# Optimization experiments

Hardware: AMD Instinct MI355X
Metric: run time of the kernel (lower is better)

Reference implementation:

```python
"""One layer of a hybrid diffusion / flow-matching backbone, run for two request groups with shared weights.

Trunk layer (pre-RMSNorm, adaLN modulation, plain residual adds):
  h = RMSNorm(x) * (1 + scale1) + shift1
  x = x + gate1 * W_o( sigmoid(za) * GQA_attn(h) + sigmoid(zr) * HGRN2_bidir(h) )
  h = RMSNorm(x) * (1 + scale2) + shift2
  x = x + gate2 * ConvFFN(h)
with one combined input projection feeding both token mixers and both merge gates.
Context tokens are modulated by c_ctx and read only context; latent tokens are modulated by c,
attend in one softmax to all latent keys (2-D axial rotary) plus all cached context keys, and
start each HGRN2 direction scan from that direction's final context state.

Inputs:
  x_prompt   (BATCH, SEQ, D_MODEL)            context tokens of new requests
  x_sample   (DEC_BATCH, DEC_SEQ, D_MODEL)    noisy latent tokens (grid width GRID_W)
  c          (DEC_BATCH, D_MODEL)             conditioning vector of the denoising requests
  cache_k    (DEC_BATCH, DEPTH, PAST_LEN, N_KV_HEADS, HEAD_DIM)  normalised context keys
  cache_v    (DEC_BATCH, DEPTH, PAST_LEN, N_KV_HEADS, HEAD_DIM)  context values
  state_hgrn (DEC_BATCH, DEPTH, 2, R_HEADS, R_DK, R_DV)          final context HGRN2 state [fwd, bwd]
  c_ctx (D_MODEL,) and the layer weights.
Outputs (tuple):
  y_prompt       (BATCH, SEQ, D_MODEL)
  y_sample       (DEC_BATCH, DEC_SEQ, D_MODEL)
  new_cache_k    (BATCH, DEPTH, SEQ, N_KV_HEADS, HEAD_DIM)
  new_cache_v    (BATCH, DEPTH, SEQ, N_KV_HEADS, HEAD_DIM)
  new_state_hgrn (BATCH, DEPTH, 2, R_HEADS, R_DK, R_DV)
"""
import jax, jax.numpy as jnp
from jax import lax
import numpy as np

D_MODEL = 1024
BATCH = 16
SEQ = 256
DEPTH = 1
DEC_BATCH = 8
DEC_SEQ = 2048
PAST_LEN = 512

GRID_W = 64
HEAD_DIM = 64
N_HEADS = D_MODEL // HEAD_DIM
N_KV_HEADS = N_HEADS // 4
KV_GROUP = N_HEADS // N_KV_HEADS
ROPE_THETA = 10000.0
Q_BLOCK = 128
R_DK = 128
R_HEADS = D_MODEL // R_DK
R_DV = D_MODEL // R_HEADS
CHUNK = 64
D_FF = 2816
EPS = 1e-6
ATT_W = N_HEADS * HEAD_DIM
KV_W = N_KV_HEADS * HEAD_DIM
REC_K = R_HEADS * R_DK
REC_V = R_HEADS * R_DV
IN_WIDTHS = (ATT_W, KV_W, KV_W, REC_K, REC_K, REC_K, REC_V, REC_V, D_MODEL, D_MODEL)
IN_W = sum(IN_WIDTHS)
IN_SPLITS = tuple(int(s) for s in np.cumsum(IN_WIDTHS)[:-1])


def rmsnorm(x, gain):
    xf = x.astype(jnp.float32)
    y = xf * lax.rsqrt(jnp.mean(xf * xf, axis=-1, keepdims=True) + EPS)
    return (y * gain.astype(jnp.float32)).astype(x.dtype)


def axial_angles(n_tokens):
    rows = n_tokens // GRID_W
    row = jnp.repeat(jnp.arange(rows, dtype=jnp.float32), GRID_W)
    col = jnp.tile(jnp.arange(GRID_W, dtype=jnp.float32), rows)
    half = HEAD_DIM // 2
    inv_freq = 1.0 / (ROPE_THETA ** (jnp.arange(0, half, 2, dtype=jnp.float32) / half))
    return row[:, None] * inv_freq, col[:, None] * inv_freq


def _rotate(xa, ang):
    x1, x2 = jnp.split(xa, 2, axis=-1)
    cos = jnp.cos(ang)[None, :, None, :]
    sin = jnp.sin(ang)[None, :, None, :]
    return jnp.concatenate([x1 * cos - x2 * sin, x1 * sin + x2 * cos], axis=-1)


def apply_axial_rope(x, ang_row, ang_col):
    xf = x.astype(jnp.float32)
    half = HEAD_DIM // 2
    return jnp.concatenate([_rotate(xf[..., :half], ang_row), _rotate(xf[..., half:], ang_col)], axis=-1).astype(x.dtype)


def block_attention(q, k, v):
    B, Lq = q.shape[0], q.shape[1]
    nb = Lq // Q_BLOCK
    qb = q.reshape(B, nb, Q_BLOCK, N_KV_HEADS, KV_GROUP, HEAD_DIM).transpose(1, 0, 2, 3, 4, 5)
    kf = k.astype(jnp.float32)
    vf = v.astype(jnp.float32)
    scale = HEAD_DIM ** -0.5

    def one_block(qblk):
        s = jnp.einsum("bqkgd,bskd->bkgqs", qblk.astype(jnp.float32), kf) * scale
        p = jax.nn.softmax(s, axis=-1)
        return jnp.einsum("bkgqs,bskd->bqkgd", p, vf)

    o = lax.map(one_block, qb)
    return o.transpose(1, 0, 2, 3, 4, 5).reshape(B, Lq, ATT_W).astype(q.dtype)


def chunk_recurrence(q, k, v, g, s0):
    B, L, H, _ = q.shape
    DV = v.shape[-1]
    nc = L // CHUNK

    def to_chunks(a):
        return a.reshape(B, nc, CHUNK, H, a.shape[-1]).transpose(1, 0, 3, 2, 4)

    causal = jnp.tril(jnp.ones((CHUNK, CHUNK), jnp.float32))

    def step(S, inp):
        qc, kc, vc, gc = inp
        b = jnp.cumsum(gc, axis=2)
        b_last = b[:, :, -1:, :]
        q_dec = qc * jnp.exp(b)
        k_dec = kc * jnp.exp(-b)
        scores = jnp.einsum("bhtk,bhsk->bhts", q_dec, k_dec) * causal
        o = jnp.einsum("bhts,bhsv->bhtv", scores, vc) + jnp.einsum("bhtk,bhkv->bhtv", q_dec, S)
        S_new = jnp.exp(b_last[:, :, 0, :])[..., None] * S + jnp.einsum("bhsk,bhsv->bhkv", kc * jnp.exp(b_last - b), vc)
        return S_new, o

    S_fin, o = lax.scan(step, s0.astype(jnp.float32), (to_chunks(q), to_chunks(k), to_chunks(v), to_chunks(g)))
    return o.transpose(1, 0, 3, 2, 4).reshape(B, L, H, DV), S_fin


def token_mixer(h, w_in, w_o, q_gain, k_gain, r_gain, lb, ang_row, ang_col, ctx_k, ctx_v, s0_fwd, s0_bwd):
    B, L, _ = h.shape
    f32 = jnp.float32
    aq, ak, av, rq, rf_fwd, rf_bwd, ri, rg, za, zr = jnp.split(h @ w_in, IN_SPLITS, axis=-1)
    q = rmsnorm(aq.reshape(B, L, N_HEADS, HEAD_DIM), q_gain)
    k = rmsnorm(ak.reshape(B, L, N_KV_HEADS, HEAD_DIM), k_gain)
    v = av.reshape(B, L, N_KV_HEADS, HEAD_DIM)
    if ctx_k is None:
        k_all, v_all = k, v
    else:
        q = apply_axial_rope(q, ang_row, ang_col)
        k = apply_axial_rope(k, ang_row, ang_col)
        k_all = jnp.concatenate([k, ctx_k.astype(k.dtype)], axis=1)
        v_all = jnp.concatenate([v, ctx_v.astype(v.dtype)], axis=1)
    attn = block_attention(q, k_all, v_all)
    rqf = jax.nn.silu(rq.astype(f32)).reshape(B, L, R_HEADS, R_DK) * (R_DK ** -0.5)
    rif = ri.astype(f32).reshape(B, L, R_HEADS, R_DV)

    def gates(zf, lb_d):
        f = lb_d + (1.0 - lb_d) * jax.nn.sigmoid(zf.astype(f32).reshape(B, L, R_HEADS, R_DK))
        return 1.0 - f, jnp.log(f)

    k_f, g_f = gates(rf_fwd, lb[0])
    k_b, g_b = gates(rf_bwd, lb[1])
    if s0_fwd is None:
        s0_fwd = jnp.zeros((B, R_HEADS, R_DK, R_DV), f32)
        s0_bwd = jnp.zeros((B, R_HEADS, R_DK, R_DV), f32)
    o_f, S_f = chunk_recurrence(rqf, k_f, rif, g_f, s0_fwd)
    o_b, S_b = chunk_recurrence(rqf[:, ::-1], k_b[:, ::-1], rif[:, ::-1], g_b[:, ::-1], s0_bwd)
    o_rec = rmsnorm(o_f + o_b[:, ::-1], r_gain) * jax.nn.silu(rg.astype(f32)).reshape(B, L, R_HEADS, R_DV)
    rec = o_rec.reshape(B, L, REC_V).astype(h.dtype)
    merged = jax.nn.sigmoid(za) * attn + jax.nn.sigmoid(zr) * rec
    return merged @ w_o, k, v, S_f, S_b


def conv_ffn(h, w_up, conv_w, conv_b, w_down):
    u = h @ w_up
    up = jnp.pad(u, ((0, 0), (1, 1), (0, 0)))
    u = up[:, :-2] * conv_w[0] + up[:, 1:-1] * conv_w[1] + up[:, 2:] * conv_w[2] + conv_b
    a, b = jnp.split(u, 2, axis=-1)
    return (jax.nn.silu(a) * b) @ w_down


def adaln(cond, w, b):
    mod = (jax.nn.silu(cond) @ w + b).reshape(cond.shape[0], 6, D_MODEL)
    return tuple(mod[:, i][:, None, :] for i in range(6))


def setup_inputs(seed: int = 0) -> dict:
    key = jax.random.key(seed)
    ks = jax.random.split(key, 24)
    d = D_MODEL

    def nrm(k, shape, s):
        return jax.random.normal(k, shape, jnp.float32) * s

    return {
        "x_prompt": nrm(ks[0], (BATCH, SEQ, d), 1.0),
        "x_sample": nrm(ks[1], (DEC_BATCH, DEC_SEQ, d), 1.0),
        "c": nrm(ks[2], (DEC_BATCH, d), 1.0),
        "cache_k": nrm(ks[3], (DEC_BATCH, DEPTH, PAST_LEN, N_KV_HEADS, HEAD_DIM), 1.0),
        "cache_v": nrm(ks[4], (DEC_BATCH, DEPTH, PAST_LEN, N_KV_HEADS, HEAD_DIM), 1.0),
        "state_hgrn": nrm(ks[5], (DEC_BATCH, DEPTH, 2, R_HEADS, R_DK, R_DV), 0.5),
        "c_ctx": nrm(ks[6], (d,), 1.0),
        "ada_w": nrm(ks[7], (DEPTH, d, 6 * d), 0.5 * d ** -0.5),
        "ada_b": nrm(ks[8], (DEPTH, 6 * d), 0.02),
        "norm1": 1.0 + nrm(ks[9], (DEPTH, d), 0.02),
        "norm2": 1.0 + nrm(ks[10], (DEPTH, d), 0.02),
        "w_in": nrm(ks[11], (DEPTH, d, IN_W), d ** -0.5),
        "q_norm": 1.0 + nrm(ks[12], (DEPTH, HEAD_DIM), 0.02),
        "k_norm": 1.0 + nrm(ks[13], (DEPTH, HEAD_DIM), 0.02),
        "hgrn_lb_logits": nrm(ks[14], (2, DEPTH + 1, REC_K), 0.1),
        "hgrn_norm": 1.0 + nrm(ks[15], (DEPTH, R_DV), 0.02),
        "w_o": nrm(ks[16], (DEPTH, d, d), d ** -0.5),
        "w_up": nrm(ks[17], (DEPTH, d, 2 * D_FF), d ** -0.5),
        "conv_w": nrm(ks[18], (DEPTH, 3, 2 * D_FF), 3 ** -0.5),
        "conv_b": nrm(ks[19], (DEPTH, 2 * D_FF), 0.02),
        "w_down": nrm(ks[20], (DEPTH, D_FF, d), D_FF ** -0.5),
        "final_norm": 1.0 + nrm(ks[21], (d,), 0.02),
    }


def reference(x_prompt, x_sample, c, cache_k, cache_v, state_hgrn, c_ctx, ada_w, ada_b, norm1, norm2,
              w_in, q_norm, k_norm, hgrn_lb_logits, hgrn_norm, w_o, w_up, conv_w, conv_b, w_down, final_norm):
    lb_all = jnp.cumsum(jax.nn.softmax(hgrn_lb_logits.astype(jnp.float32), axis=1), axis=1)
    ang_row, ang_col = axial_angles(x_sample.shape[1])
    xp, xs = x_prompt, x_sample
    new_k, new_v, new_s = [], [], []
    for l in range(DEPTH):
        lb = lb_all[:, l].reshape(2, R_HEADS, R_DK)
        sh1, sc1, g1, sh2, sc2, g2 = adaln(c_ctx[None, :], ada_w[l], ada_b[l])
        h = rmsnorm(xp, norm1[l]) * (1.0 + sc1) + sh1
        out, k_c, v_c, s_f, s_b = token_mixer(h, w_in[l], w_o[l], q_norm[l], k_norm[l], hgrn_norm[l], lb,
                                              None, None, None, None, None, None)
        xp = xp + g1 * out
        h = rmsnorm(xp, norm2[l]) * (1.0 + sc2) + sh2
        xp = xp + g2 * conv_ffn(h, w_up[l], conv_w[l], conv_b[l], w_down[l])
        new_k.append(k_c)
        new_v.append(v_c)
        new_s.append(jnp.stack([s_f, s_b], axis=1).astype(xp.dtype))
        sh1, sc1, g1, sh2, sc2, g2 = adaln(c, ada_w[l], ada_b[l])
        h = rmsnorm(xs, norm1[l]) * (1.0 + sc1) + sh1
        out, _, _, _, _ = token_mixer(h, w_in[l], w_o[l], q_norm[l], k_norm[l], hgrn_norm[l], lb,
                                      ang_row, ang_col, cache_k[:, l], cache_v[:, l],
                                      state_hgrn[:, l, 0], state_hgrn[:, l, 1])
        xs = xs + g1 * out
        h = rmsnorm(xs, norm2[l]) * (1.0 + sc2) + sh2
        xs = xs + g2 * conv_ffn(h, w_up[l], conv_w[l], conv_b[l], w_down[l])
    y_prompt = rmsnorm(xp, final_norm)
    y_sample = rmsnorm(xs, final_norm)
    new_cache_k = jnp.stack(new_k, axis=1)
    new_cache_v = jnp.stack(new_v, axis=1)
    new_state_hgrn = jnp.stack(new_s, axis=1)
    return (y_prompt, y_sample, new_cache_k, new_cache_v, new_state_hgrn)
```

## Files before the change

kernel.hip:

```cpp
#include <hip/hip_runtime.h>
#include <hip/hip_cooperative_groups.h>
#include <hip/hip_bf16.h>
#include <cstdio>
#include <cstdint>
#include <cmath>
namespace cg = cooperative_groups;

constexpr int DM = 1024, NPR = 4096  , MTOT = 20480, MH = 10240  ;
constexpr int INW = 8704, DFF = 2816, UPW = 5632;
constexpr int KVP = 256;
constexpr float EPS = 1e-6f;
constexpr float QSCALE = 0.125f * 1.4426950408889634f;

#define GAS __attribute__((address_space(1)))
#define LAS __attribute__((address_space(3)))
typedef unsigned short bf16_t;
typedef float f32x2 __attribute__((ext_vector_type(2)));
typedef unsigned u32x2 __attribute__((ext_vector_type(2)));
typedef float f32x16 __attribute__((ext_vector_type(16)));

__device__ __forceinline__ float bf2f(unsigned short h) { return __uint_as_float(((unsigned)h) << 16); }
__device__ __forceinline__ float bflo(unsigned w) { return __uint_as_float(w << 16); }
__device__ __forceinline__ float bfhi(unsigned w) { return __uint_as_float(w & 0xffff0000u); }
__device__ __forceinline__ float fsigmoid(float x) { return __builtin_amdgcn_rcpf(1.0f + __expf(-x)); }
// ... 509 lines not shown
    VRD(3); SBAR(); GAPA(C0=__builtin_amdgcn_mfma_f32_32x32x16_bf16(kf[6],qr[3],C0,0,0,0),   P1[10],P1[11],P1[12],P1[13], pw3[0]=PKW(P1,8), pw3[1]=PKW(P1,10), pw3); \
    VRD(7); SBAR(); GAPA(C1=__builtin_amdgcn_mfma_f32_32x32x16_bf16(kf[7],qr[3],C1,0,0,0),   P1[14],P1[15],0.f,0.f,       pw3[2]=PKW(P1,12),pw3[3]=PKW(P1,14), pw3); \
    l_reg+=sacc; \
    if(GK){DMA_K((t)+3,sl_cur);} if(GV){DMA_V((t)+1,sl_next);} \
    CMASK(C0,C1,t); \
    { float a=MX3(C0[0],C0[1],C1[0]),b=MX3(C0[2],C0[3],C1[1]); a=MX3(a,C1[2],C1[3]); \
      _Pragma("unroll") for(int r=4;r<16;r+=4){a=MX3(a,C0[r],C0[r+1]);b=MX3(b,C0[r+2],C0[r+3]);a=MX3(a,C1[r],C1[r+1]);b=MX3(b,C1[r+2],C1[r+3]);} \
      float rm=__builtin_fmaxf(a,b); { auto rr=__builtin_amdgcn_permlane32_swap(__float_as_uint(rm),__float_as_uint(rm),false,false); rm=__builtin_fmaxf(__uint_as_float(rr[0]),__uint_as_float(rr[1])); } \
      resc=false; \
      if(__builtin_expect(__any(rm>(float)THRL),0)){ const float dl=__builtin_fmaxf(rm,0.f); mhat+=dl; \
        _Pragma("unroll") for(int r=0;r<16;++r){C0[r]-=dl;C1[r]-=dl;} \
        _Pragma("unroll") for(int r=0;r<16;++r)negm[r]=-mhat; asm volatile("":"+v"(negm)); \
        const float f=__builtin_amdgcn_exp2f(-dl); l_reg*=f; if(hi==0)wsf[r32]=f; resc=true; } } \
    SBAR(); \
    GAPB(o[0]=__builtin_amdgcn_mfma_f32_32x32x16_bf16(PAF(0),VFR(0),o[0],0,0,0), C0,0); \
    GAPB(o[1]=__builtin_amdgcn_mfma_f32_32x32x16_bf16(PAF(0),VFR(4),o[1],0,0,0), C0,4); \
    KRD(GL,0); GAPB(o[0]=__builtin_amdgcn_mfma_f32_32x32x16_bf16(PAF(1),VFR(1),o[0],0,0,0), C0,8); \
    KRD(GL,1); GAPB(o[1]=__builtin_amdgcn_mfma_f32_32x32x16_bf16(PAF(1),VFR(5),o[1],0,0,0), C0,12); \
    KRD(GL,2); GAPB(o[0]=__builtin_amdgcn_mfma_f32_32x32x16_bf16(PAF(2),VFR(2),o[0],0,0,0), C1,0); \
    KRD(GL,3); GAPB(o[1]=__builtin_amdgcn_mfma_f32_32x32x16_bf16(PAF(2),VFR(6),o[1],0,0,0), C1,4); \
    GAPB(o[0]=__builtin_amdgcn_mfma_f32_32x32x16_bf16(PAF(3),VFR(3),o[0],0,0,0), C1,8); \
    GAPB(o[1]=__builtin_amdgcn_mfma_f32_32x32x16_bf16(PAF(3),VFR(7),o[1],0,0,0), C1,12); \
    }while(0)
  int t=1;
  for(;t+5<NT;t+=2){
    STEP(pB0,pB1,pA0,pA1,t,true,true,true);     WAIT_BAR(2); RESC(); ROT();
    STEP(pA0,pA1,pB0,pB1,t+1,true,true,true);   WAIT_BAR(2); RESC(); ROT();
  }
  #define ENDW(tt) do{ if((tt)+3<NT){WAIT_BAR(2);} else if((tt)+2<NT){WAIT_BAR(1);} else {WAIT_BAR(0);} }while(0)
  for(;t+1<NT;t+=2){
    STEP(pB0,pB1,pA0,pA1,t,(t+3<NT),(t+1<NT),(t+1<NT));       ENDW(t);   RESC(); ROT();
    STEP(pA0,pA1,pB0,pB1,t+1,(t+4<NT),(t+2<NT),(t+2<NT));     ENDW(t+1); RESC(); ROT();
  }
  STEP(pB0,pB1,pA0,pA1,NT-1,false,false,false); RESC();
  { float sacc=pB0[0]+pB0[1]; _Pragma("unroll") for(int r=2;r<16;++r)sacc+=pB0[r]; _Pragma("unroll") for(int r=0;r<16;++r)sacc+=pB1[r]; l_reg+=sacc;
    pw0=(u32x4){PKW(pB0,0),PKW(pB0,2),PKW(pB0,4),PKW(pB0,6)};pw1=(u32x4){PKW(pB0,8),PKW(pB0,10),PKW(pB0,12),PKW(pB0,14)};pw2=(u32x4){PKW(pB1,0),PKW(pB1,2),PKW(pB1,4),PKW(pB1,6)};pw3=(u32x4){PKW(pB1,8),PKW(pB1,10),PKW(pB1,12),PKW(pB1,14)};
    SBAR(); pv(o,vb0+sl_cur,PAF(0),PAF(1),PAF(2),PAF(3)); }
  #undef PKW
  #undef PAF
  #undef VFR
  #undef PIN
  #undef MX3
  #undef GAPA
  #undef GAPB
  #undef EX
  #undef VRD
  #undef KRD
  #undef STEP
  #undef ENDW
  {auto rr=__builtin_amdgcn_permlane32_swap(__float_as_uint(l_reg),__float_as_uint(l_reg),false,false);l_reg=__uint_as_float(rr[0])+__uint_as_float(rr[1]);}
  if(hi==0)wsf[32+r32]=l_reg;asm volatile("s_waitcnt lgkmcnt(0)":::"memory");
  float rli[16];
  #pragma unroll
  for(int r=0;r<16;++r)rli[r]=__builtin_amdgcn_rcpf(wsf[32+crow(r,hi)]);
  bf16*Ow=Ou+(long)(wid*QBLK)*DM;
  { bf16*stg=(bf16*)(shm+LDS_OST)+wid*2048;
    #pragma unroll
    for(int r=0;r<16;++r){const int orow=crow(r,hi);
      #pragma unroll
      for(int d0=0;d0<2;++d0)stg[orow*64+d0*32+r32]=__float2bfloat16(o[d0][r]*rli[r]);}
    asm volatile("s_waitcnt lgkmcnt(0)":::"memory");
    #pragma unroll
    for(int i=0;i<4;++i){const int row=i*8+(lane>>3),ch=lane&7; const u32x4 v=*(const u32x4*)(stg+row*64+ch*8); if(wr_)ATTN_STORE16(Ow+(long)row*DM+ch*8,v);} }
  asm volatile("s_waitcnt lgkmcnt(0)\n\ts_barrier":::"memory");
  #undef DMA_K
  #undef DMA_V
  #undef CMASK
  #undef START
  #undef RESC
  #undef ROT
}
constexpr int ATTN_LDS_BYTES=LDS_BYTES;
#undef SBAR
#undef WAIT_BAR
}

#ifndef MK_SINGLE
#define MK_SINGLE 1
#endif
constexpr int NWAVES = 8, NTHR = 512;
constexpr size_t MiB = 1u << 20;
constexpr size_t WS_CTL = 0, WS_BAR = 8192, WS_MOD = 32768, WS_ROWSS = 262144, CTL_ZERO_BYTES = 262144 + 20480 * 4, WS_SHW = 1024 * 1024, WS_GAM = 1280 * 1024, WS_ROPE = 512 * 1024, WS_LBT = 528 * 1024, WS_MODB = 768 * 1024;
constexpr size_t WS_WIN = 2 * MiB, WS_WO = 19 * MiB, WS_WUP = 21 * MiB, WS_WDN = 32 * MiB;
constexpr size_t WS_H = 38 * MiB, WS_Q = 58 * MiB, WS_ZA = 78 * MiB, WS_RQ = 98 * MiB, WS_GF = 118 * MiB, WS_GB = 138 * MiB, WS_RI = 158 * MiB, WS_PP = 178 * MiB, WS_K = 198 * MiB, WS_V = 205 * MiB;
constexpr size_t WS_U = 58 * MiB, WS_ACT = 168 * MiB, WS_H2 = 223 * MiB, WS_END = 243 * MiB;
constexpr int RING_BYTES = 131072, LDS_BYTES = 147456;
constexpr int N_PHASES = 21;

typedef unsigned v4u __attribute__((ext_vector_type(4)));
#define LDS_WAIT() asm volatile("s_waitcnt lgkmcnt(0)" ::: "memory")
__device__ __forceinline__ unsigned f2bf(float f) { unsigned u = __builtin_bit_cast(unsigned, f); return (u + 0x7fffu + ((u >> 16) & 1u)) >> 16; }
__device__ __forceinline__ unsigned pk2(float lo, float hi) { return pg8::cvt_pk_bf16(lo, hi); }

#define RLX_AGENT __ATOMIC_RELAXED, __HIP_MEMORY_SCOPE_AGENT
#define XB_TMO      128
#define XB_XCNT(j)  (256  + 64 * (j))
#define XB_XSUB(j)  (1280 + 64 * (j))
#define XB_XGEN(j)  (2304 + 64 * (j))
#define XB_TOP      3328
#define XB_TOPGEN   3392
#define XCD_BAR_WORDS 3456
#define XB_SPIN_CAP (1u << 18)

__device__ __forceinline__ unsigned xb_ld(unsigned* p)              { return __hip_atomic_load(p, __ATOMIC_RELAXED, __HIP_MEMORY_SCOPE_AGENT); }
__device__ __forceinline__ unsigned xb_add(unsigned* p, unsigned v) { return __hip_atomic_fetch_add(p, v, __ATOMIC_RELAXED, __HIP_MEMORY_SCOPE_AGENT); }
__device__ __forceinline__ unsigned xb_xcc_id() { return (unsigned)__builtin_amdgcn_s_getreg((3 << 11) | 20) & 0xFu; }
#define XB_SPIN(cond, bar) do { unsigned _sp = 0; while (cond) { __builtin_amdgcn_s_sleep(1); \
    if ((++_sp & 255u) == 0u) { if (xb_ld(&(bar)[XB_TMO])) break; if (_sp > XB_SPIN_CAP) { atomicAdd(&(bar)[XB_TMO], 1u); break; } } } } while (0)

struct XcdBarrier {
    unsigned* bar; unsigned x;
    volatile LAS unsigned* st;
};

__device__ __forceinline__ XcdBarrier xcd_barrier_post(unsigned* bar, volatile LAS unsigned* st) {
    XcdBarrier b; b.bar = bar; b.x = xb_xcc_id(); b.st = st;
    if (threadIdx.x == 0) (void)xb_add(&bar[XB_XCNT(b.x)], 1u);
    return b;
}
__device__ __forceinline__ void xcd_barrier_complete(unsigned* bar, unsigned x, unsigned& nloc, unsigned& nx) {
    const unsigned G = gridDim.x * gridDim.y * gridDim.z;
    unsigned sum, cnt, mine, sp = 0u;
    for (;;) {
        sum = 0u; cnt = 0u; mine = 0u;
#pragma unroll
        for (unsigned j = 0; j < 16; ++j) { const unsigned c = xb_ld(&bar[XB_XCNT(j)]); sum += c; cnt += (c > 0u) ? 1u : 0u; mine = (j == x) ? c : mine; }
        if (sum == G) break;
        __builtin_amdgcn_s_sleep(1);
        if ((++sp & 255u) == 0u) { if (xb_ld(&bar[XB_TMO])) break; if (sp > XB_SPIN_CAP) { atomicAdd(&bar[XB_TMO], 1u); break; } }
    }
    nloc = mine > 0u ? mine : 1u; nx = cnt > 0u ? cnt : 1u;
}

__device__ __forceinline__ void xcd_barrier(const XcdBarrier& b) {
    asm volatile("s_waitcnt vmcnt(0)" ::: "memory");
    __syncthreads();
    if (threadIdx.x == 0) {
        unsigned* bar = b.bar;
        __builtin_amdgcn_s_waitcnt(0);
        unsigned nloc = b.st[0], nx = b.st[1];
        if (nloc == 0u) { xcd_barrier_complete(bar, b.x, nloc, nx); b.st[0] = nloc; b.st[1] = nx; }
        const unsigned old = xb_add(&bar[XB_XSUB(b.x)], 1u);
        const unsigned gen = old / nloc;
        if (old + 1u == (gen + 1u) * nloc) {
            __builtin_amdgcn_fence(__ATOMIC_RELEASE, "agent");
            asm volatile("s_waitcnt vmcnt(0)" ::: "memory");
            const unsigned og = xb_add(&bar[XB_TOP], 1u);
            const unsigned tg = og / nx;
            if (og + 1u == (tg + 1u) * nx) xb_add(&bar[XB_TOPGEN], 1u);
            else XB_SPIN(xb_ld(&bar[XB_TOPGEN]) == tg, bar);
            __builtin_amdgcn_fence(__ATOMIC_ACQUIRE, "agent");
            xb_add(&bar[XB_XGEN(b.x)], 1u);
            asm volatile("s_waitcnt vmcnt(0)" ::: "memory");
        } else {
            XB_SPIN(xb_ld(&bar[XB_XGEN(b.x)]) == gen, bar);
            __builtin_amdgcn_fence(__ATOMIC_ACQUIRE, "agent");
            asm volatile("s_waitcnt vmcnt(0)" ::: "memory");
        }
    }
    __syncthreads();
}

struct Args { const float* in[22]; float* out; unsigned char* ws; int ph_lo, ph_hi; };

__device__ __forceinline__ void p0_transpose_item(const float* W, int K, int N, bf16_t* WT, int prow0, int lc0, LAS float* scr, int kb, int lane) {
    const int k0 = 64 * kb;
#pragma unroll 8
    for (int i = 0; i < 32; ++i) { const int kk = 2 * i + (lane >> 5); scr[kk * 33 + (lane & 31)] = W[(size_t)(k0 + kk) * N + lc0 + (lane & 31)]; }
// ... 111 lines not shown
            const float kd0 = kk0 * __expf(-bb0), kd1 = kk1 * __expf(-bb1);
            const float kt0 = kk0 * __expf(t0 - bb0), kt1 = kk1 * __expf(t1 - bb1);
            const int ti = 8 * w + i;
            *(LAS unsigned*)(lds + R_QD + ti * 272 + lane * 4) = pk2(qd0, qd1);
            *(LAS unsigned*)(lds + R_KD + ti * 272 + lane * 4) = pk2(kd0, kd1);
            const unsigned f0 = f2bf(kt0), f1 = f2bf(kt1);
            if (i & 1) { k2a[i >> 1] |= f0 << 16; k2b[i >> 1] |= f1 << 16; va[i >> 1] |= (vk[i] & 0xffffu) << 16; vb[i >> 1] |= vk[i] & 0xffff0000u; }
            else { k2a[i >> 1] = f0; k2b[i >> 1] = f1; va[i >> 1] = vk[i] & 0xffffu; vb[i >> 1] = vk[i] >> 16; }
        }
        *(LAS v4u*)(lds + R_K2T + (2 * lane) * 144 + 16 * w) = (v4u){k2a[0], k2a[1], k2a[2], k2a[3]};
        *(LAS v4u*)(lds + R_K2T + (2 * lane + 1) * 144 + 16 * w) = (v4u){k2b[0], k2b[1], k2b[2], k2b[3]};
        *(LAS v4u*)(lds + R_VT + (2 * lane) * 144 + 16 * w) = (v4u){va[0], va[1], va[2], va[3]};
        *(LAS v4u*)(lds + R_VT + (2 * lane + 1) * 144 + 16 * w) = (v4u){vb[0], vb[1], vb[2], vb[3]};
        __syncthreads();
        if (w < 4) {
            const int ti = w >> 1, si = w & 1;
            f32x16 sc;
#pragma unroll
            for (int r = 0; r < 16; ++r) sc[r] = 0.f;
            if (w != 1) {
#pragma unroll
                for (int ks = 0; ks < 8; ++ks) {
                    const pg8::bf16x8 af = *(const LAS pg8::bf16x8*)(lds + R_QD + (ti * 32 + r32) * 272 + (16 * ks + 8 * hi) * 2);
                    const pg8::bf16x8 bf = *(const LAS pg8::bf16x8*)(lds + R_KD + (si * 32 + r32) * 272 + (16 * ks + 8 * hi) * 2);
                    sc = __builtin_amdgcn_mfma_f32_32x32x16_bf16(af, bf, sc, 0, 0, 0);
                }
            }
#pragma unroll
            for (int r = 0; r < 16; ++r) { const int t = ti * 32 + crow(r, hi), s = si * 32 + r32; const float v = (t >= s) ? sc[r] : 0.f;
                *(LAS unsigned short*)(lds + R_SC + t * 144 + s * 2) = (unsigned short)f2bf(v); }
        }
        __syncthreads();
        {
            const int to = w >> 2, dvo = w & 3;
            f32x16 o;
#pragma unroll
            for (int r = 0; r < 16; ++r) o[r] = 0.f;
#pragma unroll
            for (int ks = 0; ks < 4; ++ks) {
                const pg8::bf16x8 af = *(const LAS pg8::bf16x8*)(lds + R_SC + (to * 32 + r32) * 144 + (16 * ks + 8 * hi) * 2);
                const pg8::bf16x8 bf = *(const LAS pg8::bf16x8*)(lds + R_VT + (dvo * 32 + r32) * 144 + (16 * ks + 8 * hi) * 2);
                o = __builtin_amdgcn_mfma_f32_32x32x16_bf16(af, bf, o, 0, 0, 0);
            }
#pragma unroll
            for (int ks = 0; ks < 8; ++ks) {
                const pg8::bf16x8 af = *(const LAS pg8::bf16x8*)(lds + R_QD + (to * 32 + r32) * 272 + (16 * ks + 8 * hi) * 2);
                const pg8::bf16x8 bf = *(const LAS pg8::bf16x8*)(lds + R_ST + (dvo * 32 + r32) * 272 + (16 * ks + 8 * hi) * 2);
                o = __builtin_amdgcn_mfma_f32_32x32x16_bf16(af, bf, o, 0, 0, 0);
            }
            if (wr_)
#pragma unroll
            for (int r = 0; r < 16; ++r) { const int t = to * 32 + crow(r, hi); G[(size_t)REC_ROW(c, t) * DM + colb + dvo * 32 + r32] = (bf16_t)f2bf(o[r]); }
            float dec[16];
#pragma unroll
            for (int r = 0; r < 16; ++r) dec[r] = *(const LAS float*)(lds + R_DEC + (kb * 32 + crow(r, hi)) * 4);
#pragma unroll
            for (int x = 0; x < 2; ++x)
#pragma unroll
                for (int r = 0; r < 16; ++r) S[x][r] *= dec[r];
#pragma unroll
            for (int ks = 0; ks < 4; ++ks) {
                const pg8::bf16x8 af = *(const LAS pg8::bf16x8*)(lds + R_K2T + (kb * 32 + r32) * 144 + (16 * ks + 8 * hi) * 2);
#pragma unroll
                for (int x = 0; x < 2; ++x) {
                    const pg8::bf16x8 bf = *(const LAS pg8::bf16x8*)(lds + R_VT + ((dvt0 + x) * 32 + r32) * 144 + (16 * ks + 8 * hi) * 2);
                    S[x] = __builtin_amdgcn_mfma_f32_32x32x16_bf16(af, bf, S[x], 0, 0, 0);
                }
            }
        }
        __syncthreads();
        REC_WRITE_ST();
    }
    if (sfin && wr_) {
#pragma unroll
        for (int x = 0; x < 2; ++x)
#pragma unroll
            for (int r = 0; r < 16; ++r) sfin[(size_t)(kb * 32 + crow(r, hi)) * 128 + (dvt0 + x) * 32 + r32] = S[x][r];
    }
#undef REC_WRITE_ST
#undef REC_ROW
#undef REC_LOAD
}

__global__ void __launch_bounds__(NTHR, 2) fwd_mega(Args args) {
    extern __shared__ __attribute__((aligned(16))) unsigned char lds_raw[];
    LAS unsigned char* lds = (LAS unsigned char*)lds_raw;
    const int G = gridDim.x, bx = blockIdx.x, NGW = G * NWAVES;
typedef const __attribute__((address_space(4))) Args* KArgs;
#define PH_IDS() int tid = threadIdx.x; asm volatile("" : "+v"(tid)); const int lane = tid & 63, wave = __builtin_amdgcn_readfirstlane(tid >> 6), gw = bx * NWAVES + wave; (void)lane; (void)gw; \
    KArgs ap = (KArgs)__builtin_amdgcn_kernarg_segment_ptr(); asm volatile("" : "+s"(ap)); unsigned char* const ws = ap->ws; float* const dout = ap->out; (void)ws; (void)dout;
#define AIN(i) (ap->in[i])
#define WSB(off) ((bf16_t*)(ws + (off)))
#define WSF(off) ((float*)(ws + (off)))
    const int lo = args.ph_lo, hi_ph = args.ph_hi;
    volatile LAS unsigned* bst = (volatile LAS unsigned*)(lds + RING_BYTES + 64);
    if (threadIdx.x < 2) bst[threadIdx.x] = 0u;
    __syncthreads();
    XcdBarrier xbar = xcd_barrier_post((unsigned*)(args.ws + WS_BAR), bst);
    cg::grid_group grid = cg::this_grid();
#ifndef PHMASK
#define PHMASK 0xFFFF
#endif
#define PEN(j) (((PHMASK) >> (j)) & 1)
#ifndef DUPMASK
#define DUPMASK 0
#endif
#define DUP(j) (((DUPMASK) >> (j)) & 1)
#define IN(k) (lo <= (k) && (k) < hi_ph)
#define SEAM(k) do { if (IN(k) && IN((k) + 1)) { if (lo < 0) grid.sync();     xcd_barrier(xbar); } } while (0)

    if (PEN(10) && IN(0)) { PH_IDS(); p0_prep(ap, lds, gw, NGW, wave, lane); if (DUP(10)) p0_prep(ap, lds, gw, NGW, wave, lane, true); SEAM(0); }

    for (int hf = 0; hf < 2; ++hf) {
        const int pb = 1 + hf * 10;
        if (PEN(0) && IN(pb + 0)) { PH_IDS(); for (int rep_ = 0; rep_ <= DUP(0); ++rep_) {
            const float* xp = AIN(0); const float* xs = AIN(1); const float* adab = AIN(8); const float* mod = WSF(WS_MOD); bf16_t* H = WSB(WS_H); bf16_t* Kb = WSB(WS_K); bf16_t* Vb = WSB(WS_V);
            for (int r = gw; r < MH; r += NGW) { const int grow = hf * MH + r; const float* src = grow < NPR ? xp + (size_t)grow * DM : xs + (size_t)(grow - NPR) * DM;
                norm_row<0>(src, AIN(9), mod + mod_of_row(grow) * 6144, adab, 0, 1024, H + (size_t)r * DM, nullptr, lane); }
            if (hf == 0) { float* modb = WSF(WS_MODB); for (int i = gw * 64 + lane; i < 9 * 6144; i += NGW * 64) modb[i] = mod[i] + adab[i % 6144];
                float* gam = WSF(WS_GAM); const float* n2 = AIN(10); for (int i = gw * 64 + lane; i < 9 * 1024; i += NGW * 64) { const int b = i >> 10, cc = i & 1023; gam[i] = n2[cc] * (1.0f + mod[b * 6144 + 4096 + cc] + adab[4096 + cc]); }
                float* shw = WSF(WS_SHW); const bf16_t* WUP = WSB(WS_WUP);
                for (int p = gw; p < UPW; p += NGW) {
                    const v4u w0 = *(const v4u*)(WUP + (size_t)p * DM + 16 * lane), w1 = *(const v4u*)(WUP + (size_t)p * DM + 16 * lane + 8);
                    float wv[16];
#pragma unroll
                    for (int q = 0; q < 4; ++q) { wv[2 * q] = bflo(w0[q]); wv[2 * q + 1] = bfhi(w0[q]); wv[8 + 2 * q] = bflo(w1[q]); wv[8 + 2 * q + 1] = bfhi(w1[q]); }
                    const int T = p >> 8, pl = p & 255, lc = T * 256 + ((pl >> 5) & 3) * 64 + (pl >> 7) * 32 + (pl & 31);
#pragma unroll 1
                    for (int b = 0; b < 9; ++b) { float s = 0.f;
#pragma unroll
                        for (int q = 0; q < 4; ++q) { const pg8::f32x4 a = *(const pg8::f32x4*)(mod + b * 6144 + 3072 + 16 * lane + 4 * q) + *(const pg8::f32x4*)(adab + 3072 + 16 * lane + 4 * q);
                            s += a[0] * wv[4 * q] + a[1] * wv[4 * q + 1] + a[2] * wv[4 * q + 2] + a[3] * wv[4 * q + 3]; }
                        s = wave_sum(s); if (lane == 0) shw[b * UPW + lc] = s; }
                }
            }
            const int nb = hf ? 5 : 3, b0 = hf ? 3 : 0;
            for (int r = gw; r < 2 * nb * 512; r += NGW) { const int kv = r / (nb * 512), rr = r % (nb * 512), b = rr >> 9, p = rr & 511;
                const float* src = (kv ? AIN(4) : AIN(3)) + ((size_t)(b0 + b) * 512 + p) * KVP + 4 * lane;
                bf16_t* dst = (kv ? Vb : Kb) + (size_t)((hf ? b * 2560 : NPR + b * 2560) + 2048 + p) * KVP + 4 * lane;
                const pg8::f32x4 v = *(const pg8::f32x4*)src; u32x2 wv; wv.x = pk2(v[0], v[1]); wv.y = pk2(v[2], v[3]); *(u32x2*)dst = wv; }
            }
            SEAM(pb + 0);
        }
        if (PEN(1) && IN(pb + 1)) { PH_IDS(); for (int rep_ = 0; rep_ <= DUP(1); ++rep_) {
            pg8::Gemm g{WSB(WS_H), WSB(WS_WIN), MH, INW, DM}; pg8::StaticOrder S; S.init(MH, INW, G, bx);
            float* nck = dout + (size_t)MTOT * DM; float* ncv = nck + (size_t)NPR * KVP;
            pg8::EpiInProj E{WSB(WS_Q), WSB(WS_K), WSB(WS_V), WSB(WS_RQ), WSB(WS_GF), WSB(WS_GB), WSB(WS_RI), WSB(WS_ZA), WSB(WS_PP), nck, ncv, AIN(12), AIN(13), WSF(WS_LBT), WSF(WS_ROPE), hf};
            pg8::gemm_phase<pg8::EpiInProj, pg8::StaticOrder, true, true>(lds, g, S, E);
            }
            SEAM(pb + 1);
        }
        if (PEN(2) && IN(pb + 2)) { PH_IDS(); for (int rep_ = 0; rep_ <= DUP(2); ++rep_) {
            const int nlong = hf ? 80 : 48, nbig = hf ? 640 : 384, nshort = hf ? 0 : 256, nsmall = hf ? 0 : 256;
#ifndef DUPREC
#define DUPREC 0
#endif
#ifndef DUPATT
#define DUPATT 0
#endif
            const int ndl = DUPREC ? nlong : 0, nda = DUPATT ? nbig : 0;
            const int ntot = ndl + nda + nlong + nbig + nshort + nsmall;
            LAS int* slot = (LAS int*)(lds + RING_BYTES); unsigned* ctl = (unsigned*)(ws + WS_CTL);
            bf16_t* Qb = WSB(WS_Q); bf16_t* Kb = WSB(WS_K); bf16_t* Vb = WSB(WS_V); bf16_t* RQ = WSB(WS_RQ); bf16_t* GF = WSB(WS_GF); bf16_t* GB = WSB(WS_GB); bf16_t* RI = WSB(WS_RI);
            float* nst = dout + (size_t)MTOT * DM + 2 * (size_t)NPR * KVP;
            for (;;) {
                __syncthreads();
                if (tid == 0) *slot = (int)atomicAdd(ctl + 64 * hf, 1u);
                __syncthreads();
                int it = *slot;
                if (it >= ntot) break;
                bool wr = true;
                if (it < ndl) wr = false; else { it -= ndl; if (it < nda) { wr = false; it += nlong; } else it -= nda; }
                if (it < nlong) {
                    const int b = it >> 4, rh = (it >> 1) & 7, dir = it & 1; const int bglob = hf ? 3 + b : b;
                    rec_scan(lds, RQ, dir ? GB : GF, RI, (hf ? 0 : NPR) + b * 2048, 2048, rh, dir, AIN(5) + (size_t)((bglob * 2 + dir) * 8 + rh) * 16384, nullptr, wr);
                } else if ((it -= nlong) < nbig) {
                    const int gq = it & 3, qb = (it >> 2) & 7, kvh = (it >> 5) & 3, b = it >> 7, h = kvh * 4 + gq;
                    const int lrow0 = (hf ? 0 : NPR) + b * 2048 + qb * 256, kvr0 = (hf ? 0 : NPR) + b * 2560;
                    attn_body::attn_unit<8>((const attn_body::bf16*)(Qb + (size_t)lrow0 * DM + h * 64), (const attn_body::bf16*)(Kb + (size_t)kvr0 * KVP + kvh * 64), (const attn_body::bf16*)(Vb + (size_t)kvr0 * KVP + kvh * 64),
                                            (attn_body::bf16*)(Qb + (size_t)lrow0 * DM + h * 64), 40, (char*)lds_raw, wr);
                } else if ((it -= nbig) < nshort) {
                    const int seq = it >> 4, rh = (it >> 1) & 7, dir = it & 1;
                    rec_scan(lds, RQ, dir ? GB : GF, RI, seq * 256, 256, rh, dir, nullptr, nst + (size_t)((seq * 2 + dir) * 8 + rh) * 16384);
                } else {
                    it -= nshort; const int seq = it >> 4, h = it & 15, kvh = h >> 2;
                    attn_body::attn_unit<8>((const attn_body::bf16*)(Qb + (size_t)(seq * 256) * DM + h * 64), (const attn_body::bf16*)(Kb + (size_t)(seq * 256) * KVP + kvh * 64), (const attn_body::bf16*)(Vb + (size_t)(seq * 256) * KVP + kvh * 64),
                                            (attn_body::bf16*)(Qb + (size_t)(seq * 256) * DM + h * 64), 4, (char*)lds_raw);
                }
            }
            }
            SEAM(pb + 2);
        }
        if (PEN(3) && IN(pb + 3)) { PH_IDS(); for (int rep_ = 0; rep_ <= DUP(3); ++rep_) {
            const float* hg = AIN(15); bf16_t* Qb = WSB(WS_Q); bf16_t* ZA = WSB(WS_ZA); bf16_t* GF = WSB(WS_GF); bf16_t* GB = WSB(WS_GB); bf16_t* PP = WSB(WS_PP); bf16_t* H = WSB(WS_H);
            for (int r = gw; r < MH; r += NGW) {
                const size_t off = (size_t)r * DM + 16 * lane;
                v4u o[2], z[2], f[2], bq[2], p[2];
#pragma unroll
                for (int e = 0; e < 2; ++e) { o[e] = *(const v4u*)(Qb + off + 8 * e); z[e] = *(const v4u*)(ZA + off + 8 * e); f[e] = *(const v4u*)(GF + off + 8 * e); bq[e] = *(const v4u*)(GB + off + 8 * e); p[e] = *(const v4u*)(PP + off + 8 * e); }
                float s[16]; float ss = 0.f;
#pragma unroll
                for (int e = 0; e < 2; ++e)
#pragma unroll
                    for (int q = 0; q < 4; ++q) { s[8 * e + 2 * q] = bflo(f[e][q]) + bflo(bq[e][q]); s[8 * e + 2 * q + 1] = bfhi(f[e][q]) + bfhi(bq[e][q]); }
#pragma unroll
                for (int q = 0; q < 16; ++q) ss += s[q] * s[q];
                ss += __shfl_xor(ss, 1); ss += __shfl_xor(ss, 2); ss += __shfl_xor(ss, 4);
                const float rs = __builtin_amdgcn_rsqf(ss * (1.0f / 128.0f) + EPS);
                const int gc = (16 * lane) & 127;
                v4u outw[2];
#pragma unroll
                for (int e = 0; e < 2; ++e)
#pragma unroll
                    for (int q = 0; q < 4; ++q) {
                        const int i0 = 8 * e + 2 * q;
                        const float m0 = bflo(o[e][q]) * bflo(z[e][q]) + bflo(p[e][q]) * (s[i0] * rs * hg[gc + i0]);
                        const float m1 = bfhi(o[e][q]) * bfhi(z[e][q]) + bfhi(p[e][q]) * (s[i0 + 1] * rs * hg[gc + i0 + 1]);
                        outw[e][q] = pk2(m0, m1);
                    }
                *(v4u*)(H + off) = outw[0]; *(v4u*)(H + off + 8) = outw[1];
            }
            }
            SEAM(pb + 3);
        }
        if (PEN(4) && IN(pb + 4)) { PH_IDS(); for (int rep_ = 0; rep_ <= DUP(4); ++rep_) {
            pg8::Gemm g{WSB(WS_H), WSB(WS_WO), MH, DM, DM}; pg8::StaticOrder S; S.init(MH, DM, G, bx);
            pg8::EpiResidW E{AIN(0), AIN(1), dout, WSF(WS_MODB), WSF(WS_GAM), WSB(WS_H2), WSF(WS_ROWSS), 2048, hf};
            pg8::gemm_phase<pg8::EpiResidW, pg8::StaticOrder, true, true>(lds, g, S, E);
            }
            SEAM(pb + 4);
        }
        if (PEN(6) && IN(pb + 6)) { PH_IDS(); for (int rep_ = 0; rep_ <= DUP(6); ++rep_) {
            pg8::Gemm g{WSB(WS_H2), WSB(WS_WUP), MH, UPW, DM}; pg8::StaticOrder S; S.init(MH, UPW, G, bx);
            pg8::EpiUp E{WSB(WS_U), UPW, WSF(WS_ROWSS), WSF(WS_SHW), hf};
            pg8::gemm_phase<pg8::EpiUp, pg8::StaticOrder, true, true>(lds, g, S, E);
            }
            SEAM(pb + 6);
        }
        if (PEN(7) && IN(pb + 7)) { PH_IDS(); for (int rep_ = 0; rep_ <= DUP(7); ++rep_) {
            const float* cw = AIN(18); const float* cb = AIN(19); const bf16_t* U = WSB(WS_U); bf16_t* ACT = WSB(WS_ACT);
            for (int item = gw; item < (MH / 16) * 11; item += NGW) {
                const int run = item / 11, st = item - run * 11, r0 = run * 16, grow0 = hf * MH + r0;
                const int t0 = grow0 < NPR ? (grow0 & 255) : ((grow0 - NPR) & 2047); const int Ls = grow0 < NPR ? 256 : 2048;
                const int c = (st * 64 + lane) * 4;
                const pg8::f32x4 wa0 = *(const pg8::f32x4*)(cw + c), wa1 = *(const pg8::f32x4*)(cw + UPW + c), wa2 = *(const pg8::f32x4*)(cw + 2 * UPW + c), ba = *(const pg8::f32x4*)(cb + c);
                const pg8::f32x4 wb0 = *(const pg8::f32x4*)(cw + DFF + c), wb1 = *(const pg8::f32x4*)(cw + UPW + DFF + c), wb2 = *(const pg8::f32x4*)(cw + 2 * UPW + DFF + c), bb = *(const pg8::f32x4*)(cb + DFF + c);
                const bf16_t* up = U + (size_t)r0 * UPW + c;
                u32x2 pa = {0u, 0u}, pb2 = {0u, 0u};
                if (t0 > 0) { pa = *(const u32x2*)(up - UPW); pb2 = *(const u32x2*)(up - UPW + DFF); }
                u32x2 ca = *(const u32x2*)(up), cb2 = *(const u32x2*)(up + DFF);
#pragma unroll
                for (int i = 0; i < 16; ++i) {
                    u32x2 na = {0u, 0u}, nb = {0u, 0u};
                    if (t0 + i < Ls - 1) { na = *(const u32x2*)(up + (size_t)(i + 1) * UPW); nb = *(const u32x2*)(up + (size_t)(i + 1) * UPW + DFF); }
                    pg8::f32x4 a, b;
                    a[0] = wa0[0] * bflo(pa.x) + wa1[0] * bflo(ca.x) + wa2[0] * bflo(na.x) + ba[0]; a[1] = wa0[1] * bfhi(pa.x) + wa1[1] * bfhi(ca.x) + wa2[1] * bfhi(na.x) + ba[1];
                    a[2] = wa0[2] * bflo(pa.y) + wa1[2] * bflo(ca.y) + wa2[2] * bflo(na.y) + ba[2]; a[3] = wa0[3] * bfhi(pa.y) + wa1[3] * bfhi(ca.y) + wa2[3] * bfhi(na.y) + ba[3];
                    b[0] = wb0[0] * bflo(pb2.x) + wb1[0] * bflo(cb2.x) + wb2[0] * bflo(nb.x) + bb[0]; b[1] = wb0[1] * bfhi(pb2.x) + wb1[1] * bfhi(cb2.x) + wb2[1] * bfhi(nb.x) + bb[1];
                    b[2] = wb0[2] * bflo(pb2.y) + wb1[2] * bflo(cb2.y) + wb2[2] * bflo(nb.y) + bb[2]; b[3] = wb0[3] * bfhi(pb2.y) + wb1[3] * bfhi(cb2.y) + wb2[3] * bfhi(nb.y) + bb[3];
                    u32x2 wv; wv.x = pk2(fsilu(a[0]) * b[0], fsilu(a[1]) * b[1]); wv.y = pk2(fsilu(a[2]) * b[2], fsilu(a[3]) * b[3]);
                    *(u32x2*)(ACT + (size_t)(r0 + i) * DFF + c) = wv;
                    pa = ca; pb2 = cb2; ca = na; cb2 = nb;
                }
            }
            }
            SEAM(pb + 7);
        }
        if (PEN(8) && IN(pb + 8)) { PH_IDS(); for (int rep_ = 0; rep_ <= DUP(8); ++rep_) {
            pg8::Gemm g{WSB(WS_ACT), WSB(WS_WDN), MH, DM, DFF}; pg8::StaticOrder S; S.init(MH, DM, G, bx);
            pg8::EpiResid E{dout, dout + (size_t)NPR * DM, dout, WSF(WS_MODB), 5120, hf};
            pg8::gemm_phase<pg8::EpiResid, pg8::StaticOrder, true, true>(lds, g, S, E);
            }
            SEAM(pb + 8);
        }
        if (PEN(9) && IN(pb + 9)) { PH_IDS(); for (int rep_ = 0; rep_ <= DUP(9); ++rep_) {
            for (int r = gw; r < MH; r += NGW) { const int grow = hf * MH + r; float* row = dout + (size_t)grow * DM;
                norm_row<1>(row, AIN(21), nullptr, nullptr, 0, 0, nullptr, row, lane); }
            }
            SEAM(pb + 9);
        }
    }
#undef IN
#undef SEAM
}

extern "C" void kernel_launch(void* const* d_in, const int* in_sizes, int n_in, void* d_out, int out_size, void* d_ws, size_t ws_size, hipStream_t stream) {
    static int grid = 0;
    if (grid == 0) {
        if (n_in != 22 || ws_size < WS_END) { fprintf(stderr, "kernel_launch: unexpected n_in %d / ws_size %zu\n", n_in, ws_size); grid = -1; return; }
        int dev = 0, cus = 0, per_cu = 0;
        hipGetDevice(&dev); hipDeviceGetAttribute(&cus, hipDeviceAttributeMultiprocessorCount, dev);
        if (hipFuncSetAttribute((const void*)fwd_mega, hipFuncAttributeMaxDynamicSharedMemorySize, LDS_BYTES) != hipSuccess) { fprintf(stderr, "kernel_launch: hipFuncSetAttribute failed\n"); grid = -1; return; }
        if (hipOccupancyMaxActiveBlocksPerMultiprocessor(&per_cu, (const void*)fwd_mega, NTHR, LDS_BYTES) != hipSuccess || per_cu < 1) { fprintf(stderr, "kernel_launch: occupancy query says %d\n", per_cu); per_cu = 1; }
        (void)hipGetLastError();
        grid = cus;
    }
    if (grid < 0) return;
    hipMemsetAsync((char*)d_ws + WS_CTL, 0, CTL_ZERO_BYTES, stream);
    Args a{};
    for (int i = 0; i < 22; ++i) a.in[i] = (const float*)d_in[i];
    a.out = (float*)d_out; a.ws = (unsigned char*)d_ws;
#if MK_SINGLE
    a.ph_lo = 0; a.ph_hi = N_PHASES;
    void* kargs[] = {&a};
    hipError_t e = hipLaunchCooperativeKernel((const void*)fwd_mega, dim3(grid), dim3(NTHR), kargs, LDS_BYTES, stream);
    if (e != hipSuccess) fprintf(stderr, "kernel_launch: cooperative launch failed: %s (grid %d)\n", hipGetErrorString(e), grid);
#else
    for (int p = 0; p < N_PHASES; ++p) { a.ph_lo = p; a.ph_hi = p + 1; hipLaunchKernelGGL(fwd_mega, dim3(grid), dim3(NTHR), LDS_BYTES, stream, a); }
#endif
}
```

Measured before the change: 1.647 ms.

## Overlap norm and final-norm phases with idle blocks of adjacent GEMM phases

The second half's pre-norm (and its KV cache conversion) now runs on blocks left idle by the first half's down-projection GEMM tail, and the first half's final RMSNorm runs on idle blocks during the second half's input-projection GEMM. This removes two standalone phases and their grid barriers. To avoid clobbering live data, the second half's normed activations are staged in the output buffer and the K/V workspace is moved to a new region, which enlarges the workspace. The DUP test path in the scan phase was also adjusted to skip writes on the first repetition.

```diff
diff --git a/kernel.hip b/kernel.hip
--- a/kernel.hip
+++ b/kernel.hip
@@ -615,8 +615,8 @@
 constexpr size_t MiB = 1u << 20;
 constexpr size_t WS_CTL = 0, WS_BAR = 8192, WS_MOD = 32768, WS_ROWSS = 262144, CTL_ZERO_BYTES = 262144 + 20480 * 4, WS_SHW = 1024 * 1024, WS_GAM = 1280 * 1024, WS_ROPE = 512 * 1024, WS_LBT = 528 * 1024, WS_MODB = 768 * 1024;
 constexpr size_t WS_WIN = 2 * MiB, WS_WO = 19 * MiB, WS_WUP = 21 * MiB, WS_WDN = 32 * MiB;
-constexpr size_t WS_H = 38 * MiB, WS_Q = 58 * MiB, WS_ZA = 78 * MiB, WS_RQ = 98 * MiB, WS_GF = 118 * MiB, WS_GB = 138 * MiB, WS_RI = 158 * MiB, WS_PP = 178 * MiB, WS_K = 198 * MiB, WS_V = 205 * MiB;
-constexpr size_t WS_U = 58 * MiB, WS_ACT = 168 * MiB, WS_H2 = 223 * MiB, WS_END = 243 * MiB;
+constexpr size_t WS_H = 38 * MiB, WS_Q = 58 * MiB, WS_ZA = 78 * MiB, WS_RQ = 98 * MiB, WS_GF = 118 * MiB, WS_GB = 138 * MiB, WS_RI = 158 * MiB, WS_PP = 178 * MiB, WS_K = 243 * MiB, WS_V = 243 * MiB + 6400 * 1024;
+constexpr size_t WS_U = 58 * MiB, WS_ACT = 168 * MiB, WS_H2 = 223 * MiB, WS_END = 256 * MiB;
 constexpr int RING_BYTES = 131072, LDS_BYTES = 147456;
 constexpr int N_PHASES = 21;
 
@@ -894,16 +894,33 @@
 #undef REC_LOAD
 }
 
+typedef const __attribute__((address_space(4))) Args* KArgs;
+#define WSB(off) ((bf16_t*)(ws + (off)))
+#define WSF(off) ((float*)(ws + (off)))
+__device__ __forceinline__ bf16_t* h1_buf(unsigned char* ws, float* dout, int hfx) { return hfx ? (bf16_t*)(dout + (size_t)MH * DM) : WSB(WS_H); }
+__device__ __forceinline__ void do_norm1(KArgs ap, int hfx, int gwb, int ngwb, int lane) {
+    unsigned char* const ws = ap->ws; const float* xp = ap->in[0]; const float* xs = ap->in[1]; const float* adab = ap->in[8]; const float* mod = WSF(WS_MOD);
+    bf16_t* Hd = h1_buf(ws, ap->out, hfx); bf16_t* Kb = WSB(WS_K); bf16_t* Vb = WSB(WS_V);
+    for (int r = gwb; r < MH; r += ngwb) { const int grow = hfx * MH + r; const float* src = grow < NPR ? xp + (size_t)grow * DM : xs + (size_t)(grow - NPR) * DM;
+        norm_row<0>(src, ap->in[9], mod + mod_of_row(grow) * 6144, adab, 0, 1024, Hd + (size_t)r * DM, nullptr, lane); }
+    const int nb = hfx ? 5 : 3, b0 = hfx ? 3 : 0;
+    for (int r = gwb; r < 2 * nb * 512; r += ngwb) { const int kv = r / (nb * 512), rr = r % (nb * 512), b = rr >> 9, p = rr & 511;
+        const float* src = (kv ? ap->in[4] : ap->in[3]) + ((size_t)(b0 + b) * 512 + p) * KVP + 4 * lane;
+        bf16_t* dst = (kv ? Vb : Kb) + (size_t)((hfx ? b * 2560 : NPR + b * 2560) + 2048 + p) * KVP + 4 * lane;
+        const pg8::f32x4 v = *(const pg8::f32x4*)src; u32x2 wv; wv.x = pk2(v[0], v[1]); wv.y = pk2(v[2], v[3]); *(u32x2*)dst = wv; }
+}
+__device__ __forceinline__ void do_final(KArgs ap, int hfx, int gwb, int ngwb, int lane) {
+    float* dout = ap->out;
+    for (int r = gwb; r < MH; r += ngwb) { float* row = dout + (size_t)(hfx * MH + r) * DM; norm_row<1>(row, ap->in[21], nullptr, nullptr, 0, 0, nullptr, row, lane); }
+}
+
 __global__ void __launch_bounds__(NTHR, 2) fwd_mega(Args args) {
     extern __shared__ __attribute__((aligned(16))) unsigned char lds_raw[];
     LAS unsigned char* lds = (LAS unsigned char*)lds_raw;
     const int G = gridDim.x, bx = blockIdx.x, NGW = G * NWAVES;
-typedef const __attribute__((address_space(4))) Args* KArgs;
 #define PH_IDS() int tid = threadIdx.x; asm volatile("" : "+v"(tid)); const int lane = tid & 63, wave = __builtin_amdgcn_readfirstlane(tid >> 6), gw = bx * NWAVES + wave; (void)lane; (void)gw; \
     KArgs ap = (KArgs)__builtin_amdgcn_kernarg_segment_ptr(); asm volatile("" : "+s"(ap)); unsigned char* const ws = ap->ws; float* const dout = ap->out; (void)ws; (void)dout;
 #define AIN(i) (ap->in[i])
-#define WSB(off) ((bf16_t*)(ws + (off)))
-#define WSF(off) ((float*)(ws + (off)))
     const int lo = args.ph_lo, hi_ph = args.ph_hi;
     volatile LAS unsigned* bst = (volatile LAS unsigned*)(lds + RING_BYTES + 64);
     if (threadIdx.x < 2) bst[threadIdx.x] = 0u;
@@ -925,10 +942,9 @@
 
     for (int hf = 0; hf < 2; ++hf) {
         const int pb = 1 + hf * 10;
-        if (PEN(0) && IN(pb + 0)) { PH_IDS(); for (int rep_ = 0; rep_ <= DUP(0); ++rep_) {
-            const float* xp = AIN(0); const float* xs = AIN(1); const float* adab = AIN(8); const float* mod = WSF(WS_MOD); bf16_t* H = WSB(WS_H); bf16_t* Kb = WSB(WS_K); bf16_t* Vb = WSB(WS_V);
-            for (int r = gw; r < MH; r += NGW) { const int grow = hf * MH + r; const float* src = grow < NPR ? xp + (size_t)grow * DM : xs + (size_t)(grow - NPR) * DM;
-                norm_row<0>(src, AIN(9), mod + mod_of_row(grow) * 6144, adab, 0, 1024, H + (size_t)r * DM, nullptr, lane); }
+        if (PEN(0) && IN(pb + 0) && hf == 0) { PH_IDS(); for (int rep_ = 0; rep_ <= DUP(0); ++rep_) {
+            const float* adab = AIN(8); const float* mod = WSF(WS_MOD);
+            do_norm1(ap, 0, gw, NGW, lane);
             if (hf == 0) { float* modb = WSF(WS_MODB); for (int i = gw * 64 + lane; i < 9 * 6144; i += NGW * 64) modb[i] = mod[i] + adab[i % 6144];
                 float* gam = WSF(WS_GAM); const float* n2 = AIN(10); for (int i = gw * 64 + lane; i < 9 * 1024; i += NGW * 64) { const int b = i >> 10, cc = i & 1023; gam[i] = n2[cc] * (1.0f + mod[b * 6144 + 4096 + cc] + adab[4096 + cc]); }
                 float* shw = WSF(WS_SHW); const bf16_t* WUP = WSB(WS_WUP);
@@ -946,19 +962,16 @@
                         s = wave_sum(s); if (lane == 0) shw[b * UPW + lc] = s; }
                 }
             }
-            const int nb = hf ? 5 : 3, b0 = hf ? 3 : 0;
-            for (int r = gw; r < 2 * nb * 512; r += NGW) { const int kv = r / (nb * 512), rr = r % (nb * 512), b = rr >> 9, p = rr & 511;
-                const float* src = (kv ? AIN(4) : AIN(3)) + ((size_t)(b0 + b) * 512 + p) * KVP + 4 * lane;
-                bf16_t* dst = (kv ? Vb : Kb) + (size_t)((hf ? b * 2560 : NPR + b * 2560) + 2048 + p) * KVP + 4 * lane;
-                const pg8::f32x4 v = *(const pg8::f32x4*)src; u32x2 wv; wv.x = pk2(v[0], v[1]); wv.y = pk2(v[2], v[3]); *(u32x2*)dst = wv; }
             }
             SEAM(pb + 0);
         }
         if (PEN(1) && IN(pb + 1)) { PH_IDS(); for (int rep_ = 0; rep_ <= DUP(1); ++rep_) {
-            pg8::Gemm g{WSB(WS_H), WSB(WS_WIN), MH, INW, DM}; pg8::StaticOrder S; S.init(MH, INW, G, bx);
+            pg8::Gemm g{h1_buf(ws, dout, hf), WSB(WS_WIN), MH, INW, DM}; pg8::StaticOrder S; S.init(MH, INW, G, bx);
             float* nck = dout + (size_t)MTOT * DM; float* ncv = nck + (size_t)NPR * KVP;
             pg8::EpiInProj E{WSB(WS_Q), WSB(WS_K), WSB(WS_V), WSB(WS_RQ), WSB(WS_GF), WSB(WS_GB), WSB(WS_RI), WSB(WS_ZA), WSB(WS_PP), nck, ncv, AIN(12), AIN(13), WSF(WS_LBT), WSF(WS_ROPE), hf};
             pg8::gemm_phase<pg8::EpiInProj, pg8::StaticOrder, true, true>(lds, g, S, E);
+            if (hf == 1) { const int rem = ((MH / 256) * (INW / 256)) % G;
+                if (bx >= rem) do_final(ap, 0, (bx - rem) * NWAVES + wave, (G - rem) * NWAVES, lane); }
             }
             SEAM(pb + 1);
         }
@@ -977,11 +990,11 @@
             float* nst = dout + (size_t)MTOT * DM + 2 * (size_t)NPR * KVP;
             for (;;) {
                 __syncthreads();
-                if (tid == 0) *slot = (int)atomicAdd(ctl + 64 * hf, 1u);
+                if (tid == 0) *slot = (int)atomicAdd(ctl + 64 * hf + ((DUP(2) && rep_ == 0) ? 16 : 0), 1u);
                 __syncthreads();
                 int it = *slot;
                 if (it >= ntot) break;
-                bool wr = true;
+                bool wr = !(DUP(2) && rep_ == 0);
                 if (it < ndl) wr = false; else { it -= ndl; if (it < nda) { wr = false; it += nlong; } else it -= nda; }
                 if (it < nlong) {
                     const int b = it >> 4, rh = (it >> 1) & 7, dir = it & 1; const int bglob = hf ? 3 + b : b;
@@ -993,13 +1006,14 @@
                                             (attn_body::bf16*)(Qb + (size_t)lrow0 * DM + h * 64), 40, (char*)lds_raw, wr);
                 } else if ((it -= nbig) < nshort) {
                     const int seq = it >> 4, rh = (it >> 1) & 7, dir = it & 1;
-                    rec_scan(lds, RQ, dir ? GB : GF, RI, seq * 256, 256, rh, dir, nullptr, nst + (size_t)((seq * 2 + dir) * 8 + rh) * 16384);
+                    rec_scan(lds, RQ, dir ? GB : GF, RI, seq * 256, 256, rh, dir, nullptr, nst + (size_t)((seq * 2 + dir) * 8 + rh) * 16384, wr);
                 } else {
                     it -= nshort; const int seq = it >> 4, h = it & 15, kvh = h >> 2;
                     attn_body::attn_unit<8>((const attn_body::bf16*)(Qb + (size_t)(seq * 256) * DM + h * 64), (const attn_body::bf16*)(Kb + (size_t)(seq * 256) * KVP + kvh * 64), (const attn_body::bf16*)(Vb + (size_t)(seq * 256) * KVP + kvh * 64),
-                                            (attn_body::bf16*)(Qb + (size_t)(seq * 256) * DM + h * 64), 4, (char*)lds_raw);
+                                            (attn_body::bf16*)(Qb + (size_t)(seq * 256) * DM + h * 64), 4, (char*)lds_raw, wr);
                 }
             }
+            if (DUP(2) && rep_ == 0) xcd_barrier(xbar);
             }
             SEAM(pb + 2);
         }
@@ -1082,15 +1096,12 @@
             pg8::Gemm g{WSB(WS_ACT), WSB(WS_WDN), MH, DM, DFF}; pg8::StaticOrder S; S.init(MH, DM, G, bx);
             pg8::EpiResid E{dout, dout + (size_t)NPR * DM, dout, WSF(WS_MODB), 5120, hf};
             pg8::gemm_phase<pg8::EpiResid, pg8::StaticOrder, true, true>(lds, g, S, E);
+            if (hf == 0) { const int nun = (MH / 256) * (DM / 256); const int first = nun < G ? nun : 0;
+                if (bx >= first) do_norm1(ap, 1, (bx - first) * NWAVES + wave, (G - first) * NWAVES, lane); }
             }
             SEAM(pb + 8);
         }
-        if (PEN(9) && IN(pb + 9)) { PH_IDS(); for (int rep_ = 0; rep_ <= DUP(9); ++rep_) {
-            for (int r = gw; r < MH; r += NGW) { const int grow = hf * MH + r; float* row = dout + (size_t)grow * DM;
-                norm_row<1>(row, AIN(21), nullptr, nullptr, 0, 0, nullptr, row, lane); }
-            }
-            SEAM(pb + 9);
-        }
+        if (PEN(9) && IN(pb + 9) && hf == 1) { PH_IDS(); do_final(ap, 1, gw, NGW, lane); }
     }
 #undef IN
 #undef SEAM
```

After: 1.620 ms. About the same (-1.7%).
